# Kernel optimization log

Hardware: AMD Instinct MI355X
Metric: run time of the kernel (lower is better)

Reference implementation:

```python
import jax, jax.numpy as jnp
from jax import lax

D_MODEL = 1024
BATCH = 4
SEQ = 8192
DEPTH = 2

GRID_W = 64
CTX_LEN = 256
HEAD_DIM = 64
N_GROUPS = 4
GROUP_HEADS = D_MODEL // HEAD_DIM // N_GROUPS
GROUP_W = GROUP_HEADS * HEAD_DIM
N_KV = 2
KV_W = N_KV * HEAD_DIM
WINDOW = 128
BLOCK = 128
RET_CHUNK = 128
D_FF = ((8 * D_MODEL // 3 + 255) // 256) * 256
W_RANK = 64
A_RANK = 64
G_RANK = 128
ROPE_BASE = 10000.0
RMS_EPS = 1e-6
GN_EPS = 64e-5
DECAY_SCALE = 0.6065306597126334
N_MOD = 9
PROJ_SIZES = (GROUP_W, KV_W, KV_W,
              GROUP_W, KV_W, KV_W,
              GROUP_W, GROUP_W, GROUP_W, GROUP_W, GROUP_W,
              3 * GROUP_W, G_RANK, W_RANK, W_RANK, A_RANK, A_RANK)
PROJ_COLS = sum(PROJ_SIZES)
RWKV_MIX = 3 * GROUP_W + W_RANK + A_RANK


def rms_norm(x, g):
    xf = x.astype(jnp.float32)
    y = xf * lax.rsqrt(jnp.mean(xf * xf, -1, keepdims=True) + RMS_EPS)
    return (y * g.astype(jnp.float32)).astype(x.dtype)


def head_norm(y, g, b=None):
    yf = y.astype(jnp.float32)
    mu = jnp.mean(yf, -1, keepdims=True)
    yn = (yf - mu) * lax.rsqrt(jnp.mean(jnp.square(yf - mu), -1, keepdims=True) + GN_EPS)
    yn = yn.reshape(y.shape[:-2] + (y.shape[-2] * y.shape[-1],)) * g
    return yn if b is None else yn + b


def modulate(h, shift, scale):
    return h * (1.0 + scale) + shift


def swiglu(h, w_in, w_out):
    u = h @ w_in
    return (jax.nn.silu(u[..., :D_FF]) * u[..., D_FF:]) @ w_out


def heads(t):
    return t.reshape(t.shape[:-1] + (t.shape[-1] // HEAD_DIM, HEAD_DIM))


def flip(t):
    return jnp.flip(t, axis=1)


def split_cols(p):
    out, o = [], 0
    for s in PROJ_SIZES:
        out.append(p[..., o:o + s])
        o += s
    return out


def rope_cos_sin(pos, dim):
    inv = 1.0 / (ROPE_BASE ** (jnp.arange(0, dim, 2, dtype=jnp.float32) / dim))
    ang = pos.astype(jnp.float32)[:, None] * inv[None, :]
    return jnp.cos(ang), jnp.sin(ang)


def apply_rope(x, cos, sin):
    half = x.shape[-1] // 2
    xf = x.astype(jnp.float32)
    x1, x2 = xf[..., :half], xf[..., half:]
    c, s = cos[None, :, None, :], sin[None, :, None, :]
    return jnp.concatenate([x1 * c - x2 * s, x2 * c + x1 * s], -1).astype(x.dtype)


def apply_axial_rope(x, rope_row, rope_col):
    half = x.shape[-1] // 2
    return jnp.concatenate([apply_rope(x[..., :half], *rope_row), apply_rope(x[..., half:], *rope_col)], -1)


def dense_attn(q, k, v, sink=None):
    b_, tq, h, hd = q.shape
    g = h // N_KV
    qg = q.reshape(b_, tq, N_KV, g, hd)
    s = jnp.einsum('bqkgd,bskd->bkgqs', qg, k).astype(jnp.float32) * hd ** -0.5
    if sink is not None:
        sk = jnp.broadcast_to(sink.reshape(N_KV, g)[None, :, :, None, None].astype(jnp.float32), s.shape[:-1] + (1,))
        s = jnp.concatenate([s, sk], -1)
    p = jax.nn.softmax(s, axis=-1)[..., :k.shape[1]]
    o = jnp.einsum('bkgqs,bskd->bqkgd', p.astype(v.dtype), v)
    return o.reshape(b_, tq, h * hd)


def window_attn_latent(q, k, v, kc, vc, sink):
    b_, n, h, hd = q.shape
    nb = n // BLOCK
    g = h // N_KV
    qb = q.reshape(b_, nb, BLOCK, N_KV, g, hd)

    def band(t):
        tp = jnp.pad(t, ((0, 0), (BLOCK, BLOCK), (0, 0), (0, 0))).reshape(b_, nb + 2, BLOCK, N_KV, hd)
        return jnp.concatenate([tp[:, :-2], tp[:, 1:-1], tp[:, 2:]], axis=2)

    kw, vw = band(k), band(v)
    scale = hd ** -0.5
    s_win = jnp.einsum('bnqkgd,bnskd->bnkgqs', qb, kw).astype(jnp.float32) * scale
    s_ctx = jnp.einsum('bnqkgd,bskd->bnkgqs', qb, kc).astype(jnp.float32) * scale
    qpos = jnp.arange(nb)[:, None, None] * BLOCK + jnp.arange(BLOCK)[None, :, None]
    kpos = jnp.arange(nb)[:, None, None] * BLOCK - BLOCK + jnp.arange(3 * BLOCK)[None, None, :]
    valid = (jnp.abs(kpos - qpos) <= WINDOW) & (kpos >= 0) & (kpos < n)
    s_win = jnp.where(valid[None, :, None, None], s_win, -jnp.inf)
    sk = jnp.broadcast_to(sink.reshape(N_KV, g)[None, None, :, :, None, None].astype(jnp.float32), s_ctx.shape[:-1] + (1,))
    p = jax.nn.softmax(jnp.concatenate([s_win, s_ctx, sk], -1), axis=-1)
    w3 = 3 * BLOCK
    o = (jnp.einsum('bnkgqs,bnskd->bnqkgd', p[..., :w3].astype(v.dtype), vw)
         + jnp.einsum('bnkgqs,bskd->bnqkgd', p[..., w3:w3 + kc.shape[1]].astype(vc.dtype), vc))
    return o.reshape(b_, n, h * hd)


def global_attn_latent(q, k_all, v_all):
    b_, n, h, hd = q.shape
    nb = n // BLOCK
    qb = jnp.moveaxis(q.reshape(b_, nb, BLOCK, h, hd), 1, 0)
    ob = lax.map(lambda qi: dense_attn(qi, k_all, v_all), qb)
    return jnp.moveaxis(ob, 0, 1).reshape(b_, n, h * hd)


def retention_chunked(q, k, v, log_gamma, s0):
    b_, t, h, dk = q.shape
    c = RET_CHUNK
    nc = t // c
    qc = q.astype(jnp.float32).reshape(b_, nc, c, h, dk)
    kc = k.astype(jnp.float32).reshape(b_, nc, c, h, dk)
    vc = v.astype(jnp.float32).reshape(b_, nc, c, h, -1)
    idx = jnp.arange(c, dtype=jnp.float32)
    rel = idx[:, None] - idx[None, :]
    d_intra = jnp.where(rel[None] >= 0, jnp.exp(jnp.maximum(rel, 0.0)[None] * log_gamma[:, None, None]), 0.0)
    att = jnp.einsum('bnihd,bnjhd->bnhij', qc, kc) * d_intra[None, None]
    o_intra = jnp.einsum('bnhij,bnjhe->bnihe', att, vc)
    k_w = jnp.exp((c - 1 - idx)[None, :] * log_gamma[:, None])
    u = jnp.einsum('bnjhd,hj,bnjhe->nbhde', kc, k_w, vc)
    chunk_decay = jnp.exp(c * log_gamma)[None, :, None, None]

    def step(s, u_n):
        return chunk_decay * s + u_n, s

    s_final, s_prev = lax.scan(step, s0, u)
    q_w = jnp.exp((idx + 1)[None, :] * log_gamma[:, None])
    o_cross = jnp.einsum('bnihd,hi,nbhde->bnihe', qc, q_w, s_prev)
    return (o_intra + o_cross).reshape(b_, t, h, -1), s_final


def token_shift(z, reverse):
    if reverse:
        return jnp.pad(z[:, 1:], ((0, 0), (0, 1), (0, 0)))
    return jnp.pad(z[:, :-1], ((0, 0), (1, 0), (0, 0)))


def rwkv7_scan(r, w, k, v, a, b, s0, reverse):
    def step(s, inp):
        r_t, w_t, k_t, v_t, a_t, b_t = inp
        sa = jnp.einsum('bhij,bhj->bhi', s, a_t)
        s = s * w_t[:, :, None, :] + sa[..., None] * b_t[:, :, None, :] + v_t[..., None] * k_t[:, :, None, :]
        return s, jnp.einsum('bhij,bhj->bhi', s, r_t)

    xs = tuple(jnp.moveaxis(t, 1, 0) for t in (r, w, k, v, a, b))
    s_final, y = lax.scan(step, s0, xs, reverse=reverse)
    return jnp.moveaxis(y, 0, 1), s_final


def rwkv7_direction(rkv, w_low, a_low, s0, reverse, mu, w0, w2, a0, a2, rho, k_k, k_a, ln_g, ln_b):
    z = jnp.concatenate([rkv, w_low, a_low], -1).astype(jnp.float32)
    z = z + mu * (token_shift(z, reverse) - z)
    r, k, v = z[..., :GROUP_W], z[..., GROUP_W:2 * GROUP_W], z[..., 2 * GROUP_W:3 * GROUP_W]
    w_in_ = z[..., 3 * GROUP_W:3 * GROUP_W + W_RANK]
    a_in = z[..., 3 * GROUP_W + W_RANK:]
    decay = jnp.exp(-DECAY_SCALE * jax.nn.sigmoid(w0 + jnp.tanh(w_in_) @ w2))
    a = jax.nn.sigmoid(a0 + a_in @ a2)
    kk = heads(k * k_k)
    kk = kk / jnp.maximum(jnp.sqrt(jnp.sum(kk * kk, -1, keepdims=True)), 1e-12)
    k_t = k * (1.0 + (a - 1.0) * k_a)
    r_h, k_h, v_h = heads(r), heads(k_t), heads(v)
    y, s_final = rwkv7_scan(r_h, heads(decay), k_h, v_h, -kk, kk * heads(a), s0, reverse)
    bonus = jnp.sum(r_h * k_h * rho, -1, keepdims=True) * v_h
    y = head_norm(y, ln_g, ln_b) + bonus.reshape(bonus.shape[:2] + (GROUP_W,))
    return y, s_final


def mixer(h, hc, w_in_l, w_out_l, sink, qk_g, ret_g, mu, w0, w2, a0, a2, rho, k_k, k_a, g2, ln_g, ln_b,
          rope_row, rope_col, rope_seq, log_gamma, need_ctx_out):
    (qa, ka, va, qb, kb, vb, qr, kr, vr, grf, grb, rkv, gd, wdf, wdb, adf, adb) = split_cols(h @ w_in_l)
    (cqa, cka, cva, cqb, ckb, cvb, cqr, ckr, cvr, cgrf, cgrb, crkv, cgd, cwdf, cwdb, cadf, cadb) = split_cols(hc @ w_in_l)
    b_ = h.shape[0]
    cka_h, cva_h = heads(cka), heads(cva)
    out_a = window_attn_latent(apply_axial_rope(heads(qa), rope_row, rope_col),
                               apply_axial_rope(heads(ka), rope_row, rope_col), heads(va), cka_h, cva_h, sink)
    ckb_h, cvb_h = rms_norm(heads(ckb), qk_g[1]), heads(cvb)
    qb_h = apply_axial_rope(rms_norm(heads(qb), qk_g[0]), rope_row, rope_col)
    kb_h = apply_axial_rope(rms_norm(heads(kb), qk_g[1]), rope_row, rope_col)
    out_b = global_attn_latent(qb_h, jnp.concatenate([kb_h, ckb_h], 1), jnp.concatenate([heads(vb), cvb_h], 1))
    zeros = jnp.zeros((b_, GROUP_HEADS, HEAD_DIM, HEAD_DIM), jnp.float32)
    k_scale = HEAD_DIM ** -0.5
    cq_r, ck_r, cv_r = heads(cqr), heads(ckr) * k_scale, heads(cvr)
    oc_f, sc_f = retention_chunked(cq_r, ck_r, cv_r, log_gamma, zeros)
    oc_b, sc_b = retention_chunked(flip(cq_r), flip(ck_r), flip(cv_r), log_gamma, zeros)
    q_r = apply_rope(heads(qr), *rope_seq)
    k_r = apply_rope(heads(kr), *rope_seq) * k_scale
    v_r = heads(vr)
    o_f, _ = retention_chunked(q_r, k_r, v_r, log_gamma, sc_f)
    o_b, _ = retention_chunked(flip(q_r), flip(k_r), flip(v_r), log_gamma, sc_b)
    out_c = head_norm(o_f, ret_g) * jax.nn.silu(grf) + head_norm(flip(o_b), ret_g) * jax.nn.silu(grb)
    yc_f, sdc_f = rwkv7_direction(crkv, cwdf, cadf, zeros, False, mu[0], w0[0], w2[0], a0[0], a2[0], rho[0], k_k, k_a, ln_g, ln_b)
    yc_b, sdc_b = rwkv7_direction(crkv, cwdb, cadb, zeros, True, mu[1], w0[1], w2[1], a0[1], a2[1], rho[1], k_k, k_a, ln_g, ln_b)
    y_f, _ = rwkv7_direction(rkv, wdf, adf, sdc_f, False, mu[0], w0[0], w2[0], a0[0], a2[0], rho[0], k_k, k_a, ln_g, ln_b)
    y_b, _ = rwkv7_direction(rkv, wdb, adb, sdc_b, True, mu[1], w0[1], w2[1], a0[1], a2[1], rho[1], k_k, k_a, ln_g, ln_b)
    out_d = (y_f + y_b) * (jax.nn.sigmoid(gd) @ g2)
    dt = h.dtype
# ... rest of the reference not shown
```

## Files before the change

### kernel.hip

```cpp
#include <hip/hip_runtime.h>
#include <hip/hip_bf16.h>
#include <hip/hip_cooperative_groups.h>
#include <cstdio>
namespace cg = cooperative_groups;

#ifndef MULTI_LAUNCH
#define MULTI_LAUNCH 0
#endif

typedef unsigned short u16;
using bf16x8 = __attribute__((ext_vector_type(8))) short;
using bf16x4 = __attribute__((ext_vector_type(4))) short;
using f32x4 = __attribute__((ext_vector_type(4))) float;

constexpr int D = 1024;
constexpr int TLAT = 32768;
constexpr int TCTX = 1024;
constexpr int TALL = TLAT + TCTX;
constexpr int SEQ = 8192;
constexpr int CTXL = 256;
constexpr int STOT = SEQ + CTXL;
constexpr int DFF = 2816;
constexpr int PC = 3456;
constexpr int P2C = 1664;
constexpr int NMOD = 9 * D;
constexpr float LOG2E = 1.4426950408889634f;
constexpr float RMS_EPS = 1e-6f;
constexpr float GN_EPS = 64e-5f;

constexpr size_t MiB = 1ull << 20;
constexpr size_t OFF_WFFI = 0;
constexpr size_t OFF_WFFO = 22 * MiB;
constexpr size_t OFF_WIN = 33 * MiB;
constexpr size_t OFF_WOUT = OFF_WIN + 27 * MiB / 4;
constexpr size_t OFF_MOD = OFF_WOUT + 2 * MiB;
constexpr size_t OFF_BAR = OFF_MOD + 384 * 1024;
constexpr size_t OFF_QCTR = OFF_MOD + 400 * 1024;
constexpr size_t OFF_CUTAB = OFF_QCTR + 256;
constexpr size_t OFF_ROPE = OFF_MOD + MiB / 2;
constexpr size_t OFF_XC = OFF_ROPE + 5 * MiB / 2;
constexpr size_t OFF_H = OFF_XC + 4 * MiB;
constexpr size_t OFF_P2 = OFF_H + 66 * MiB;
constexpr size_t OFF_BIG = OFF_P2 + 429 * MiB / 4;
constexpr size_t SZ_Q = (size_t)TALL * 256 * 2;
constexpr size_t SZ_KV2 = (size_t)4 * 2 * STOT * 64 * 2;
constexpr size_t SZ_KV4 = (size_t)4 * 4 * STOT * 64 * 2;
constexpr size_t OFF_QA = OFF_BIG;
constexpr size_t OFF_QB = OFF_QA + SZ_Q;
constexpr size_t OFF_KA = OFF_QB + SZ_Q;
constexpr size_t OFF_VA = OFF_KA + SZ_KV2;
constexpr size_t OFF_KB = OFF_VA + SZ_KV2;
constexpr size_t OFF_VB = OFF_KB + SZ_KV2;
constexpr size_t OFF_R0 = OFF_VB + SZ_KV2;
constexpr size_t OFF_QR = OFF_R0;
constexpr size_t OFF_KR = OFF_QR + SZ_Q;
constexpr size_t OFF_VR = OFF_KR + SZ_KV4;
constexpr size_t OFF_U = OFF_VR + SZ_KV4;
constexpr size_t OFF_SP = OFF_U + (size_t)16 * 66 * 2 * 4096 * 4;
constexpr size_t OFF_PREP = OFF_R0;
constexpr size_t WS_END = OFF_PREP + (size_t)32 * STOT * 384 * 2;
constexpr int YCOL0 = 768, YCOL1 = 1408;
static_assert(WS_END <= 512 * MiB, "workspace overflow");
static_assert(OFF_SP + (size_t)16 * 66 * 2 * 4096 * 2 <= 512 * MiB, "workspace overflow");
static_assert(OFF_P2 + (size_t)TALL * DFF * 2 <= 512 * MiB, "act overflow");

struct Params {
  const float *x, *c, *ctx, *c_ctx, *w_mod, *b_mod, *norm_g, *ffn_w_in, *ffn_w_out, *w_in, *w_out, *attn_sink, *qk_g,
      *ret_g, *mu, *w0, *w2, *a0, *a2, *rho, *k_k, *k_a, *g2, *ln_g, *ln_b, *final_g;
  float* out;
  unsigned char* ws;
};

__device__ __forceinline__ int TIDX() { int t = threadIdx.x; asm volatile("" : "+v"(t)); return t & 255; }
__device__ __forceinline__ int BIDX() { int t = blockIdx.x; asm volatile("" : "+s"(t)); return t; }
typedef float f32x2_t __attribute__((ext_vector_type(2)));
typedef __bf16 bf16x2_t __attribute__((ext_vector_type(2)));
__device__ __forceinline__ unsigned pk2bf(float a, float b) {
  f32x2_t v = {a, b};
  return __builtin_bit_cast(unsigned, __builtin_convertvector(v, bf16x2_t));
}
__device__ __forceinline__ u16 f2bf(float f) { return (u16)(pk2bf(f, 0.f) & 0xffffu); }
__device__ __forceinline__ float bf2f(u16 h) { return __uint_as_float(((unsigned)h) << 16); }
__device__ __forceinline__ float sigmoidf_(float x) { return __builtin_amdgcn_rcpf(1.f + __expf(-x)); }
__device__ __forceinline__ float siluf_(float x) { return x * __builtin_amdgcn_rcpf(1.f + __expf(-x)); }
__device__ __forceinline__ float tanhf_(float x) { return 1.f - 2.f * __builtin_amdgcn_rcpf(__expf(2.f * x) + 1.f); }
template <int CTRL>
__device__ __forceinline__ float dpp_f(float x) {
  return __builtin_bit_cast(float, __builtin_amdgcn_update_dpp(0, __builtin_bit_cast(int, x), CTRL, 0xf, 0xf, true));
}
__device__ __forceinline__ float row16_sum(float x) {
  x += dpp_f<0xB1>(x);
  x += dpp_f<0x4E>(x);
  x += dpp_f<0x141>(x);
  x += dpp_f<0x140>(x);
  return x;
}
__device__ __forceinline__ float wave_sum(float x) {
  x = row16_sum(x);
  x += __builtin_bit_cast(float, __builtin_amdgcn_update_dpp(0, __builtin_bit_cast(int, x), 0x142, 0xa, 0xf, false));
  x += __builtin_bit_cast(float, __builtin_amdgcn_update_dpp(0, __builtin_bit_cast(int, x), 0x143, 0xc, 0xf, false));
  return __builtin_bit_cast(float, __builtin_amdgcn_readlane(__builtin_bit_cast(int, x), 63));
}
__device__ __forceinline__ void row16_sum2(float& a, float& b) {
  a += dpp_f<0xB1>(a);  b += dpp_f<0xB1>(b);
  a += dpp_f<0x4E>(a);  b += dpp_f<0x4E>(b);
  a += dpp_f<0x141>(a); b += dpp_f<0x141>(b);
  a += dpp_f<0x140>(a); b += dpp_f<0x140>(b);
}
__device__ __forceinline__ bf16x4 pack4(float a, float b, float c, float d) {
  uint2 u = make_uint2(pk2bf(a, b), pk2bf(c, d));
  return __builtin_bit_cast(bf16x4, u);
}
__device__ __forceinline__ bf16x8 cat8(bf16x4 a, bf16x4 b) {
  bf16x8 r;
  r[0] = a[0]; r[1] = a[1]; r[2] = a[2]; r[3] = a[3]; r[4] = b[0]; r[5] = b[1]; r[6] = b[2]; r[7] = b[3];
  return r;
}
__device__ __forceinline__ const float* rrow(const float* lat, const float* cx, int r) {
  return r < TLAT ? lat + (size_t)r * D : cx + (size_t)(r - TLAT) * D;
}
__device__ __forceinline__ float* wrow(float* lat, float* cx, int r) {
  return r < TLAT ? lat + (size_t)r * D : cx + (size_t)(r - TLAT) * D;
}
__device__ __forceinline__ int mod_index(int r) { return r < TLAT ? (r >> 13) : 4; }
__device__ __forceinline__ void row_bpos(int r, int& b, int& pos) {
  if (r < TLAT) { b = r >> 13; pos = r & 8191; }
  else { int rc = r - TLAT; b = rc >> 8; pos = SEQ + (rc & 255); }
}
__device__ __forceinline__ int bpos_row(int b, int pos) {
  return pos < SEQ ? b * SEQ + pos : TLAT + b * CTXL + (pos - SEQ);
}


#define XB_TMO      128
#define XB_XCNT(j)  (256  + 64 * (j))
#define XB_XSUB(j)  (1280 + 64 * (j))
#define XB_XGEN(j)  (2304 + 64 * (j))
#define XB_TOP      3328
#define XB_TOPGEN   3392
#define XCD_BAR_WORDS 3456
#define XB_SPIN_CAP (1u << 18)
#define LAS __attribute__((address_space(3)))
__device__ __forceinline__ unsigned xb_ld(unsigned* p) { return __hip_atomic_load(p, __ATOMIC_RELAXED, __HIP_MEMORY_SCOPE_AGENT); }
__device__ __forceinline__ unsigned xb_add(unsigned* p, unsigned v) { return __hip_atomic_fetch_add(p, v, __ATOMIC_RELAXED, __HIP_MEMORY_SCOPE_AGENT); }
__device__ __forceinline__ unsigned xb_xcc_id() { return (unsigned)__builtin_amdgcn_s_getreg((3 << 11) | 20) & 0xFu; }
#define XB_SPIN(cond, bar) do { unsigned _sp = 0; while (cond) { __builtin_amdgcn_s_sleep(1); \
    if ((++_sp & 255u) == 0u) { if (xb_ld(&(bar)[XB_TMO])) break; if (_sp > XB_SPIN_CAP) { atomicAdd(&(bar)[XB_TMO], 1u); break; } } } } while (0)
struct XcdBarrier { unsigned* bar; unsigned x; volatile LAS unsigned* st; };
__device__ __forceinline__ XcdBarrier xcd_barrier_post(unsigned* bar, volatile LAS unsigned* st) {
  XcdBarrier b; b.bar = bar; b.x = xb_xcc_id(); b.st = st;
  if (threadIdx.x == 0) (void)xb_add(&bar[XB_XCNT(b.x)], 1u);
  return b;
}
__device__ __forceinline__ void xcd_barrier_complete(unsigned* bar, unsigned x, unsigned& nloc, unsigned& nx) {
  const unsigned G = gridDim.x * gridDim.y * gridDim.z;
  unsigned sum, cnt, mine, sp = 0u;
  for (;;) {
    sum = 0u; cnt = 0u; mine = 0u;
#pragma unroll
    for (unsigned j = 0; j < 16; ++j) { const unsigned c = xb_ld(&bar[XB_XCNT(j)]); sum += c; cnt += (c > 0u) ? 1u : 0u; mine = (j == x) ? c : mine; }
    if (sum == G) break;
    __builtin_amdgcn_s_sleep(1);
    if ((++sp & 255u) == 0u) { if (xb_ld(&bar[XB_TMO])) break; if (sp > XB_SPIN_CAP) { atomicAdd(&bar[XB_TMO], 1u); break; } }
  }
  nloc = mine > 0u ? mine : 1u; nx = cnt > 0u ? cnt : 1u;
}
__device__ __forceinline__ void xcd_barrier(const XcdBarrier& b) {
  asm volatile("s_waitcnt vmcnt(0)" ::: "memory");
  __syncthreads();
  if (threadIdx.x == 0) {
    unsigned* bar = b.bar;
    __builtin_amdgcn_s_waitcnt(0);
    unsigned nloc = b.st[0], nx = b.st[1];
    if (nloc == 0u) { xcd_barrier_complete(bar, b.x, nloc, nx); b.st[0] = nloc; b.st[1] = nx; }
    const unsigned old = xb_add(&bar[XB_XSUB(b.x)], 1u);
    const unsigned gen = old / nloc;
    if (old + 1u == (gen + 1u) * nloc) {
      __builtin_amdgcn_fence(__ATOMIC_RELEASE, "agent");
      asm volatile("s_waitcnt vmcnt(0)" ::: "memory");
      const unsigned og = xb_add(&bar[XB_TOP], 1u);
      const unsigned tg = og / nx;
      if (og + 1u == (tg + 1u) * nx) xb_add(&bar[XB_TOPGEN], 1u);
      else XB_SPIN(xb_ld(&bar[XB_TOPGEN]) == tg, bar);
      __builtin_amdgcn_fence(__ATOMIC_ACQUIRE, "agent");
      xb_add(&bar[XB_XGEN(b.x)], 1u);
      asm volatile("s_waitcnt vmcnt(0)" ::: "memory");
    } else {
      XB_SPIN(xb_ld(&bar[XB_XGEN(b.x)]) == gen, bar);
      __builtin_amdgcn_fence(__ATOMIC_ACQUIRE, "agent");
      asm volatile("s_waitcnt vmcnt(0)" ::: "memory");
    }
  }
  __syncthreads();
}

__device__ __forceinline__ void convert_weights(const Params& p, int layer, unsigned char* smem) {
  const int tid = TIDX();
  const int nb = gridDim.x, bid = BIDX();
  {
    float* tile = (float*)smem;
    constexpr int N_FFI = 2 * 16 * 88, N_FFO = 2 * 44 * 16, N_WIN = 16 * 54, N_WOUT = 16 * 16;
    for (int item = bid; item < N_FFI + N_FFO + N_WIN + N_WOUT; item += nb) {
      const float* src; u16* dst; int K, N, kt, nt; bool perm = false;
      int it = item;
      if (it < N_FFI) {
        int f = it / (16 * 88); it %= (16 * 88);
        K = 1024; N = 5632; kt = it / 88; nt = it % 88; perm = true;
        src = p.ffn_w_in + (size_t)(layer * 2 + f) * 1024 * 5632;
        dst = (u16*)(p.ws + OFF_WFFI) + (size_t)f * 5632 * 1024;
      } else if (it < N_FFI + N_FFO) {
        it -= N_FFI;
        int f = it / (44 * 16); it %= (44 * 16);
        K = 2816; N = 1024; kt = it / 16; nt = it % 16;
        src = p.ffn_w_out + (size_t)(layer * 2 + f) * 2816 * 1024;
        dst = (u16*)(p.ws + OFF_WFFO) + (size_t)f * 1024 * 2816;
      } else if (it < N_FFI + N_FFO + N_WIN) {
        it -= N_FFI + N_FFO;
        K = 1024; N = 3456; kt = it / 54; nt = it % 54;
        src = p.w_in + (size_t)layer * 1024 * 3456;
        dst = (u16*)(p.ws + OFF_WIN);
      } else {
        it -= N_FFI + N_FFO + N_WIN;
        K = 1024; N = 1024; kt = it / 16; nt = it % 16;
        src = p.w_out + (size_t)layer * 1024 * 1024;
        dst = (u16*)(p.ws + OFF_WOUT);
      }
      __syncthreads();
      {
        const int r = tid >> 4, c4 = tid & 15;
        int np = nt * 64 + c4 * 4;
        int scol = np;
        if (perm) {
          int blk = np >> 7, sub = (np & 127) >> 4, i = np & 15;
          scol = ((sub & 1) ? DFF : 0) + blk * 64 + (sub >> 1) * 16 + i;
        }
#pragma unroll
        for (int ps = 0; ps < 4; ++ps) {
          int k = kt * 64 + ps * 16 + r;
          float4 v = *(const float4*)(src + (size_t)k * N + scol);
          float* tp = tile + (ps * 16 + r) * 65 + c4 * 4;
          tp[0] = v.x; tp[1] = v.y; tp[2] = v.z; tp[3] = v.w;
        }
      }
      __syncthreads();
      {
        const int n = tid >> 2, kq = tid & 3;
        bf16x8 o0, o1;
#pragma unroll
        for (int i = 0; i < 8; ++i) {
          o0[i] = (short)f2bf(tile[(kq * 16 + i) * 65 + n]);
          o1[i] = (short)f2bf(tile[(kq * 16 + 8 + i) * 65 + n]);
        }
        u16* dp = dst + (size_t)(nt * 64 + n) * K + kt * 64 + kq * 16;
        *(bf16x8*)dp = o0;
        *(bf16x8*)(dp + 8) = o1;
// ... 580 lines not shown
      else { t0 = qt - 2 < 0 ? 0 : qt - 2; t1 = qt + 3 > 128 ? 128 : qt + 3; }
    } else {
      qt = ii & 3; kvh = (ii >> 2) & 1; b = ii >> 3;
      qrow0 = TLAT + b * CTXL + qt * 64; qpos0 = 0; t0 = 0; t1 = 0;
    }
    attn_item(isB ? QB : QA, isB ? KB : KA, isB ? VB : VA, concat, isB ? 256 : 0, b, kvh, qrow0, qpos0, t0, t1, 128, 132,
              (!isB) && (!isctx), isB ? nullptr : sink, smem);
  }
}

__device__ __forceinline__ void phase_retscan(const Params& p) {
  const float* U = (const float*)(p.ws + OFF_U);
  u16* SP = (u16*)(p.ws + OFF_SP);
  for (int gid = BIDX() * 256 + TIDX(); gid < 16 * 2 * 4096; gid += gridDim.x * 256) {
    int e = gid & 4095, dir = (gid >> 12) & 1, bh = gid >> 13;
    float g128 = exp2f(128.f * ret_lg(bh & 3));
    float S = 0.f;
#pragma unroll 1
    for (int n0 = 0; n0 < 66; n0 += 11) {
      float u[11];
      size_t offs[11];
#pragma unroll
      for (int k = 0; k < 11; ++k) {
        int n = n0 + k;
        int c = dir == 0 ? (n < 2 ? 64 + n : n - 2) : 65 - n;
        offs[k] = (((size_t)bh * 66 + c) * 2 + dir) * 4096 + e;
        u[k] = U[offs[k]];
      }
#pragma unroll
      for (int k = 0; k < 11; ++k) {
        SP[offs[k]] = f2bf(S);
        S = g128 * S + u[k];
      }
    }
  }
}

__device__ __forceinline__ void retout_item(const Params& p, int l, int bh, int c, unsigned char* smem) {
  const int tid = TIDX(), w = tid >> 6, lane = tid & 63, fr = lane & 15, fq = lane >> 4;
  const int b = bh >> 2, h = bh & 3;
  const u16* QR = (const u16*)(p.ws + OFF_QR);
  const u16* KR = (const u16*)(p.ws + OFF_KR) + (size_t)bh * STOT * 64;
  const u16* VR = (const u16*)(p.ws + OFF_VR) + (size_t)bh * 64 * STOT;
  const u16* SP = (const u16*)(p.ws + OFF_SP) + ((size_t)bh * 66 + c) * 2 * 4096;
  const u16* P2 = (const u16*)(p.ws + OFF_P2);
  u16* concat = (u16*)(p.ws + OFF_H);
  const int pos0 = c < 64 ? c * 128 : SEQ + (c - 64) * 128;
  const int row0 = bpos_row(b, pos0);
  u16* Kc = (u16*)smem;
  u16* Vs = Kc + 128 * 72;
  __syncthreads();
#pragma unroll
  for (int ps = 0; ps < 4; ++ps) {
    int idx = tid + ps * 256;
    int r = idx >> 3, ch = idx & 7;
    *(bf16x8*)(Kc + r * 72 + ch * 8) = *(const bf16x8*)(KR + (size_t)(pos0 + r) * 64 + ch * 8);
    int d = idx >> 4, c16 = idx & 15;
    *(bf16x8*)(Vs + d * 136 + c16 * 8) = *(const bf16x8*)(VR + (size_t)d * STOT + pos0 + c16 * 8);
  }
  __syncthreads();
  const float lg = ret_lg(h);
#pragma unroll 1
  for (int qg = 0; qg < 2; ++qg) {
    const int i = w * 32 + qg * 16 + fr;
    const int row = row0 + i;
    bf16x8 qf[2];
#pragma unroll
    for (int ks = 0; ks < 2; ++ks) qf[ks] = *(const bf16x8*)(QR + (size_t)row * 256 + h * 64 + ks * 32 + fq * 8);
    f32x4 s[8];
#pragma unroll
    for (int sub = 0; sub < 8; ++sub) {
      s[sub] = f32x4{0.f, 0.f, 0.f, 0.f};
#pragma unroll
      for (int ks = 0; ks < 2; ++ks) {
        bf16x8 a = *(const bf16x8*)(Kc + (sub * 16 + fr) * 72 + ks * 32 + fq * 8);
        s[sub] = __builtin_amdgcn_mfma_f32_16x16x32_bf16(a, qf[ks], s[sub], 0, 0, 0);
      }
    }
    float res[4][4];
#pragma unroll
    for (int dt = 0; dt < 4; ++dt)
#pragma unroll
      for (int j = 0; j < 4; ++j) res[dt][j] = 0.f;
#pragma unroll 1
    for (int dir = 0; dir < 2; ++dir) {
      f32x4 O[4];
      const float qw = dir == 0 ? __builtin_amdgcn_exp2f(lg * (float)(i + 1)) : __builtin_amdgcn_exp2f(lg * (float)(128 - i));
#pragma unroll
      for (int dt = 0; dt < 4; ++dt) {
        O[dt] = f32x4{0.f, 0.f, 0.f, 0.f};
#pragma unroll
        for (int ks = 0; ks < 2; ++ks) {
          bf16x8 a = *(const bf16x8*)(SP + dir * 4096 + (dt * 16 + fr) * 64 + ks * 32 + fq * 8);
          O[dt] = __builtin_amdgcn_mfma_f32_16x16x32_bf16(a, qf[ks], O[dt], 0, 0, 0);
        }
        O[dt] *= qw;
      }
      int fqo = fq;
      asm volatile("" : "+v"(fqo));
#pragma unroll
      for (int ks = 0; ks < 4; ++ks) {
        float pv[8];
#pragma unroll
        for (int e = 0; e < 8; ++e) {
          const int sub = 2 * ks + (e >> 2), j = e & 3;
          const int jk = sub * 16 + fqo * 4 + j;
          const int dd = dir == 0 ? i - jk : jk - i;
          pv[e] = dd >= 0 ? s[sub][j] * __builtin_amdgcn_exp2f(lg * (float)dd) : 0.f;
        }
        bf16x8 pb = cat8(pack4(pv[0], pv[1], pv[2], pv[3]), pack4(pv[4], pv[5], pv[6], pv[7]));
#pragma unroll
        for (int dt = 0; dt < 4; ++dt) {
          const u16* vp = Vs + (dt * 16 + fr) * 136 + ks * 32 + fq * 4;
          bf16x8 va = cat8(*(const bf16x4*)vp, *(const bf16x4*)(vp + 16));
          O[dt] = __builtin_amdgcn_mfma_f32_16x16x32_bf16(va, pb, O[dt], 0, 0, 0);
        }
      }
      float sm = 0.f;
#pragma unroll
      for (int dt = 0; dt < 4; ++dt)
#pragma unroll
        for (int j = 0; j < 4; ++j) sm += O[dt][j];
      sm += __shfl_xor(sm, 16); sm += __shfl_xor(sm, 32);
      const float mu = sm * (1.f / 64.f);
      float vs = 0.f;
#pragma unroll
      for (int dt = 0; dt < 4; ++dt)
#pragma unroll
        for (int j = 0; j < 4; ++j) { float dlt = O[dt][j] - mu; vs += dlt * dlt; }
      vs += __shfl_xor(vs, 16); vs += __shfl_xor(vs, 32);
      const float rstd = rsqrtf(vs * (1.f / 64.f) + GN_EPS);
#pragma unroll
      for (int dt = 0; dt < 4; ++dt) {
        const int d = dt * 16 + fq * 4;
        bf16x4 gt = *(const bf16x4*)(P2 + (size_t)row * P2C + dir * 256 + h * 64 + d);
        float4 rg = *(const float4*)(p.ret_g + (size_t)l * 256 + h * 64 + d);
        res[dt][0] += (O[dt][0] - mu) * rstd * rg.x * siluf_(bf2f((u16)gt[0]));
        res[dt][1] += (O[dt][1] - mu) * rstd * rg.y * siluf_(bf2f((u16)gt[1]));
        res[dt][2] += (O[dt][2] - mu) * rstd * rg.z * siluf_(bf2f((u16)gt[2]));
        res[dt][3] += (O[dt][3] - mu) * rstd * rg.w * siluf_(bf2f((u16)gt[3]));
      }
    }
#pragma unroll
    for (int dt = 0; dt < 4; ++dt)
      *(bf16x4*)(concat + (size_t)row * D + 512 + h * 64 + dt * 16 + fq * 4) = pack4(res[dt][0], res[dt][1], res[dt][2], res[dt][3]);
  }
}

__device__ __forceinline__ void phase_retout(const Params& p, int l, unsigned char* smem) {
  for (int item = BIDX(); item < 16 * 66; item += gridDim.x) retout_item(p, l, item / 66, item % 66, smem);
}

__device__ __forceinline__ void phase_wprep(const Params& p, int l, unsigned char* smem) {
  const int tid = TIDX(), lane = tid & 63, h = tid >> 6;
  const u16* P2 = (const u16*)(p.ws + OFF_P2);
  u16* prep = (u16*)(p.ws + OFF_PREP);
  float* twT = (float*)smem;
  float* amT = twT + 64 * 32;
  for (int item = BIDX(); item < (TALL / 32) * 2; item += gridDim.x) {
    const int dir = item & 1, row0 = (item >> 1) * 32;
    const float* mu = p.mu + ((size_t)l * 2 + dir) * 896;
    __syncthreads();
    {
      const int tok = tid >> 3, e0 = (tid & 7) * 8;
      const int row = row0 + tok;
      int b, pos;
      row_bpos(row, b, pos);
      bool has;
      int nrow;
      if (dir == 0) { has = (pos != 0) && (pos != SEQ); nrow = row - 1; }
      else { has = (pos != SEQ - 1) && (pos != STOT - 1); nrow = row + 1; }
      const u16* cw = P2 + (size_t)row * P2C + 1408 + dir * 64 + e0;
      const u16* ca = P2 + (size_t)row * P2C + 1536 + dir * 64 + e0;
      bf16x8 zw = *(const bf16x8*)cw, za = *(const bf16x8*)ca;
      bf16x8 sw = zw, sa = za;
      if (has) {
        sw = *(const bf16x8*)(P2 + (size_t)nrow * P2C + 1408 + dir * 64 + e0);
        sa = *(const bf16x8*)(P2 + (size_t)nrow * P2C + 1536 + dir * 64 + e0);
      }
#pragma unroll
      for (int e = 0; e < 8; ++e) {
        float z = bf2f((u16)zw[e]), zs = has ? bf2f((u16)sw[e]) : 0.f;
        float m = mu[768 + e0 + e];
        twT[(e0 + e) * 32 + tok] = tanhf_(z + m * (zs - z));
        float z2 = bf2f((u16)za[e]), zs2 = has ? bf2f((u16)sa[e]) : 0.f;
        float m2 = mu[832 + e0 + e];
        amT[(e0 + e) * 32 + tok] = z2 + m2 * (zs2 - z2);
      }
    }
    __syncthreads();
    const int col = tid;
    float accw[32], acca[32];
#pragma unroll
    for (int t = 0; t < 32; ++t) { accw[t] = 0.f; acca[t] = 0.f; }
    const float* w2 = p.w2 + ((size_t)l * 2 + dir) * 64 * 256 + col;
    const float* a2 = p.a2 + ((size_t)l * 2 + dir) * 64 * 256 + col;
    for (int kq = 0; kq < 64; ++kq) {
      float wv = w2[kq * 256], av = a2[kq * 256];
#pragma unroll
      for (int t4 = 0; t4 < 8; ++t4) {
        float4 a = *(const float4*)(twT + kq * 32 + t4 * 4);
        float4 bq = *(const float4*)(amT + kq * 32 + t4 * 4);
        accw[t4 * 4 + 0] += a.x * wv; accw[t4 * 4 + 1] += a.y * wv; accw[t4 * 4 + 2] += a.z * wv; accw[t4 * 4 + 3] += a.w * wv;
        acca[t4 * 4 + 0] += bq.x * av; acca[t4 * 4 + 1] += bq.y * av; acca[t4 * 4 + 2] += bq.z * av; acca[t4 * 4 + 3] += bq.w * av;
      }
    }
    const float w0v = p.w0[((size_t)l * 2 + dir) * 256 + col], a0v = p.a0[((size_t)l * 2 + dir) * 256 + col];
    const float kkv = p.k_k[(size_t)l * 256 + col], kav = p.k_a[(size_t)l * 256 + col];
    const float mur = mu[col], muk = mu[256 + col], muv = mu[512 + col];
#pragma unroll
    for (int t = 0; t < 32; ++t) {
      const int row = row0 + t;
      int b, pos;
      row_bpos(row, b, pos);
      bool has;
      int nrow;
      if (dir == 0) { has = (pos != 0) && (pos != SEQ); nrow = row - 1; }
      else { has = (pos != SEQ - 1) && (pos != STOT - 1); nrow = row + 1; }
      const u16* cp = P2 + (size_t)row * P2C + 512 + col;
      const u16* np = P2 + (size_t)(has ? nrow : row) * P2C + 512 + col;
      float zr = bf2f(cp[0]), zk = bf2f(cp[256]), zv = bf2f(cp[512]);
      float sr = has ? bf2f(np[0]) : 0.f, sk = has ? bf2f(np[256]) : 0.f, sv = has ? bf2f(np[512]) : 0.f;
      float r = zr + mur * (sr - zr), k = zk + muk * (sk - zk), v = zv + muv * (sv - zv);
      float lw2 = -0.6065306597126334f * sigmoidf_(w0v + accw[t]) * LOG2E;
      float av = sigmoidf_(a0v + acca[t]);
      float kkr = k * kkv;
      float ss = wave_sum(kkr * kkr);
      float kk = kkr * rsqrtf(fmaxf(ss, 1e-24f));
      float kt = k * (1.f + (av - 1.f) * kav);
      u16* dp = prep + (((size_t)(b * 4 + h) * 2 + dir) * STOT + pos) * 384 + lane;
      dp[0] = f2bf(lw2); dp[64] = f2bf(kt); dp[128] = f2bf(kk); dp[192] = f2bf(kk * av); dp[256] = f2bf(r); dp[320] = f2bf(v);
    }
  }
}

typedef float f32x2 __attribute__((ext_vector_type(2)));
__device__ __forceinline__ void wscan_item(const Params& p, int item, unsigned char* smem) {
  const int tid = TIDX(), w = tid >> 6, lane = tid & 63;
  const int jl4 = (lane & 15) * 4, rsub = lane >> 4;
  const u16* prep = (const u16*)(p.ws + OFF_PREP);
  u16* P2w = (u16*)(p.ws + OFF_P2);
  float* bufs = (float*)smem;
  {
    const int rq = item & 3, seq = item >> 2;
    const int dir = seq & 1, h = (seq >> 1) & 3, b = seq >> 3;
    const int irow = rq * 16 + w * 4 + rsub;
    const u16* base = prep + (size_t)seq * STOT * 384;
    uint4 lreg[3];
    auto gload = [&](int ch) {
#pragma unroll
      for (int ps = 0; ps < 3; ++ps) {
        int q = tid + ps * 256;
        int sidx = q / 48, within = q % 48;
        int n = ch * 16 + sidx;
        int pos = dir == 0 ? (n < CTXL ? SEQ + n : n - CTXL) : (STOT - 1 - n);
        lreg[ps] = *(const uint4*)(base + (size_t)pos * 384 + within * 8);
      }
    };
    auto lstore = [&](int buf) {
#pragma unroll
      for (int ps = 0; ps < 3; ++ps) {
        int q = tid + ps * 256;
        int sidx = q / 48, within = q % 48;
        float* dp = bufs + buf * 6144 + sidx * 384 + within * 8;
        uint4 u = lreg[ps];
        float4 lo = make_float4(__uint_as_float(u.x << 16), __uint_as_float(u.x & 0xffff0000u), __uint_as_float(u.y << 16), __uint_as_float(u.y & 0xffff0000u));
        float4 hi = make_float4(__uint_as_float(u.z << 16), __uint_as_float(u.z & 0xffff0000u), __uint_as_float(u.w << 16), __uint_as_float(u.w & 0xffff0000u));
        if (within < 8) {
          lo.x = __builtin_amdgcn_exp2f(lo.x); lo.y = __builtin_amdgcn_exp2f(lo.y); lo.z = __builtin_amdgcn_exp2f(lo.z); lo.w = __builtin_amdgcn_exp2f(lo.w);
          hi.x = __builtin_amdgcn_exp2f(hi.x); hi.y = __builtin_amdgcn_exp2f(hi.y); hi.z = __builtin_amdgcn_exp2f(hi.z); hi.w = __builtin_amdgcn_exp2f(hi.w);
        }
        *(float4*)dp = lo;
        *(float4*)(dp + 4) = hi;
      }
    };
    f32x2 S01 = {0.f, 0.f}, S23 = {0.f, 0.f};
    __syncthreads();
    gload(0);
    lstore(0);
    __syncthreads();
    constexpr int NCH = STOT / 16;
    for (int ch = 0; ch < NCH; ++ch) {
      if (ch + 1 < NCH) gload(ch + 1);
      const float* bp = bufs + (ch & 1) * 6144;
      const int n0 = ch * 16;
      const int pos0 = dir == 0 ? (n0 < CTXL ? SEQ + n0 : n0 - CTXL) : (STOT - 1 - n0);
      u16* yp = P2w + (size_t)bpos_row(b, pos0) * P2C + (dir == 0 ? YCOL0 : YCOL1) + h * 64 + irow;
      const int ystride = dir == 0 ? P2C : -P2C;
      float4 Wq[3], Kq[3], Nq[3], Bq[3], Rq[3];
      float Vq[3];
#define SCAN_LD(slot, st)                                        \
      do {                                                         \
        const float* sp_ = bp + (st) * 384;                        \
        Wq[slot] = *(const float4*)(sp_ + jl4);                    \
        Kq[slot] = *(const float4*)(sp_ + 64 + jl4);               \
        Nq[slot] = *(const float4*)(sp_ + 128 + jl4);              \
        Bq[slot] = *(const float4*)(sp_ + 192 + jl4);              \
        Rq[slot] = *(const float4*)(sp_ + 256 + jl4);              \
        Vq[slot] = sp_[320 + irow];                                \
      } while (0)
      SCAN_LD(0, 0);
      SCAN_LD(1, 1);
      SCAN_LD(2, 2);
      float ypart = 0.f;
#pragma unroll
      for (int s = 0; s < 16; ++s) {
        const int sl = s % 3;
        const float4 wv = Wq[sl], kt = Kq[sl], kk = Nq[sl], bb = Bq[sl], rr = Rq[sl];
        const float v = Vq[sl];
        if (s + 3 < 16) SCAN_LD(sl, s + 3);
        const f32x2 vv = {v, v};
        f32x2 A01 = S01 * f32x2{wv.x, wv.y} + vv * f32x2{kt.x, kt.y};
        f32x2 A23 = S23 * f32x2{wv.z, wv.w} + vv * f32x2{kt.z, kt.w};
        f32x2 pp = S01 * f32x2{kk.x, kk.y} + S23 * f32x2{kk.z, kk.w};
        float sa = pp.x + pp.y;
        float yprev = ypart;
        row16_sum2(sa, yprev);
        if (s > 0) { if ((lane & 15) == 0) yp[(s - 1) * ystride] = f2bf(yprev); }
        const f32x2 nsa = {-sa, -sa};
        S01 = nsa * f32x2{bb.x, bb.y} + A01;
        S23 = nsa * f32x2{bb.z, bb.w} + A23;
        f32x2 yy = S01 * f32x2{rr.x, rr.y} + S23 * f32x2{rr.z, rr.w};
        ypart = yy.x + yy.y;
      }
      {
        float ylast = row16_sum(ypart);
        if ((lane & 15) == 0) yp[15 * ystride] = f2bf(ylast);
      }
#undef SCAN_LD
      if (ch + 1 < NCH) lstore((ch + 1) & 1);
      __syncthreads();
    }
  }
}

__device__ __forceinline__ void phase_scan_attn(const Params& p, int l, unsigned char* smem) {
  const int G = gridDim.x, tid = TIDX(), bid = BIDX();
  if (G > 128 && G <= 2048) {
    int* keys = (int*)smem;
    int* red = keys + 2048;
    const int* cutab = (const int*)(p.ws + OFF_CUTAB);
    __syncthreads();
    for (int i = tid; i < G; i += 256) keys[i] = cutab[i];
    if (tid == 0) { red[0] = 0; red[1] = 0; }
    __syncthreads();
    for (int i = 128 + tid; i < G; i += 256) {
      const int ki = keys[i];
      bool m = false;
      for (int j = 0; j < 128; ++j) m = m || (keys[j] == ki);
      if (!m) atomicAdd(&red[0], 1);
      if (m && i == bid) red[1] = 1;
    }
    __syncthreads();
    const int eligible = red[0], mine = red[1];
    __syncthreads();
    if (bid < 128) {
      __builtin_amdgcn_s_setprio(3);
      wscan_item(p, bid, smem);
      __builtin_amdgcn_s_setprio(0);
    } else if (eligible < 64 || !mine) {
      attn_worker(p, l, smem);
    }
  } else {
    for (int item = bid; item < 128; item += G) wscan_item(p, item, smem);
    attn_worker(p, l, smem);
  }
}

__device__ __forceinline__ float half8_sum(float x) {
  x += dpp_f<0xB1>(x);
  x += dpp_f<0x4E>(x);
  x += dpp_f<0x141>(x);
  return x;
}
__device__ __forceinline__ void phase_wfin(const Params& p, int l, unsigned char* smem) {
  const int tid = TIDX(), col = tid;
  const u16* P2 = (const u16*)(p.ws + OFF_P2);
  const u16* prep = (const u16*)(p.ws + OFF_PREP);
  u16* concat = (u16*)(p.ws + OFF_H);
  float* sgT = (float*)smem;
  float* gateL = sgT + 128 * 16;
  const float* g2 = p.g2 + (size_t)l * 128 * 256 + col;
  const int j = tid & 31, tsub = tid >> 5, head = j >> 3, c8 = (j & 7) * 8, ch0 = head * 64 + c8;
  float lng[8], lnb[8], rho[2][8];
#pragma unroll
  for (int e = 0; e < 8; ++e) {
    lng[e] = p.ln_g[(size_t)l * 256 + ch0 + e];
    lnb[e] = p.ln_b[(size_t)l * 256 + ch0 + e];
    rho[0][e] = p.rho[((size_t)l * 2 + 0) * 256 + ch0 + e];
    rho[1][e] = p.rho[((size_t)l * 2 + 1) * 256 + ch0 + e];
  }
  for (int item = BIDX(); item < TALL / 16; item += gridDim.x) {
    const int row0 = item * 16;
    __syncthreads();
    {
      const int tok = tid >> 4, k0 = (tid & 15) * 8;
      bf16x8 g = *(const bf16x8*)(P2 + (size_t)(row0 + tok) * P2C + 1280 + k0);
#pragma unroll
      for (int e = 0; e < 8; ++e) sgT[(k0 + e) * 16 + tok] = sigmoidf_(bf2f((u16)g[e]));
    }
    __syncthreads();
    float acc[16];
#pragma unroll
    for (int t = 0; t < 16; ++t) acc[t] = 0.f;
    for (int k = 0; k < 128; ++k) {
      float gv = g2[k * 256];
#pragma unroll
      for (int t4 = 0; t4 < 4; ++t4) {
        float4 a = *(const float4*)(sgT + k * 16 + t4 * 4);
        acc[t4 * 4 + 0] += a.x * gv; acc[t4 * 4 + 1] += a.y * gv; acc[t4 * 4 + 2] += a.z * gv; acc[t4 * 4 + 3] += a.w * gv;
      }
    }
#pragma unroll
    for (int t = 0; t < 16; ++t) gateL[t * 256 + col] = acc[t];
    __syncthreads();
#pragma unroll
    for (int pass = 0; pass < 2; ++pass) {
      const int tok = pass * 8 + tsub, row = row0 + tok;
      int b, pos;
      row_bpos(row, b, pos);
      float tot[8];
#pragma unroll
      for (int e = 0; e < 8; ++e) tot[e] = 0.f;
#pragma unroll
      for (int dir = 0; dir < 2; ++dir) {
        const bf16x8 y8 = *(const bf16x8*)(P2 + (size_t)row * P2C + (dir == 0 ? YCOL0 : YCOL1) + ch0);
        const u16* pp = prep + (((size_t)(b * 4 + head) * 2 + dir) * STOT + pos) * 384 + c8;
        const bf16x8 kt8 = *(const bf16x8*)(pp + 64), r8 = *(const bf16x8*)(pp + 256), v8 = *(const bf16x8*)(pp + 320);
        float y[8], s1 = 0.f, s3 = 0.f;
#pragma unroll
        for (int e = 0; e < 8; ++e) {
          y[e] = bf2f((u16)y8[e]);
          s1 += y[e];
          s3 += bf2f((u16)r8[e]) * bf2f((u16)kt8[e]) * rho[dir][e];
        }
        s1 = half8_sum(s1);
        s3 = half8_sum(s3);
        const float mu = s1 * (1.f / 64.f);
        float s2 = 0.f;
#pragma unroll
        for (int e = 0; e < 8; ++e) { y[e] -= mu; s2 += y[e] * y[e]; }
        s2 = half8_sum(s2);
        const float rstd = rsqrtf(s2 * (1.f / 64.f) + GN_EPS);
#pragma unroll
        for (int e = 0; e < 8; ++e) tot[e] += y[e] * rstd * lng[e] + lnb[e] + s3 * bf2f((u16)v8[e]);
      }
      const float4 g0 = *(const float4*)(gateL + tok * 256 + ch0), g1 = *(const float4*)(gateL + tok * 256 + ch0 + 4);
      bf16x8 o = cat8(pack4(tot[0] * g0.x, tot[1] * g0.y, tot[2] * g0.z, tot[3] * g0.w),
                      pack4(tot[4] * g1.x, tot[5] * g1.y, tot[6] * g1.z, tot[7] * g1.w));
      *(bf16x8*)(concat + (size_t)row * D + 768 + ch0) = o;
    }
  }
}

constexpr int N_PHASES = 1 + 2 * 16 + 1;
__device__ __forceinline__ void run_phase(const Params& p, int ph, unsigned char* smem) {
  if (ph == 0) { phase_init(p, smem); return; }
  if (ph == N_PHASES - 1) { phase_final_norm(p); return; }
  const int l = (ph - 1) / 16, s = (ph - 1) % 16;
  float* xc = (float*)(p.ws + OFF_XC);
  const float* lat_in = (l == 0 && s < 3) ? p.x : p.out;
  const float* cx_in = (l == 0 && s < 3) ? p.ctx : xc;
  const u16* H = (const u16*)(p.ws + OFF_H);
  const u16* ACT = (const u16*)(p.ws + OFF_P2);
  switch (s) {
    case 0: phase_norm(p, l, 0, lat_in, cx_in); break;
    case 1: phase_ffn_in(p, l, 0, smem); break;
    case 2: phase_resid_gemm(p, l, ACT, (const u16*)(p.ws + OFF_WFFO) + (size_t)0 * 1024 * DFF, DFF, 2, 0.5f, lat_in, cx_in, p.out, xc, smem); break;
    case 3: phase_norm(p, l, 1, p.out, xc); break;
    case 4: phase_inproj(p, l, smem); break;
    case 5: phase_retU(p, smem); break;
    case 6: phase_retscan(p); break;
    case 7: phase_retout(p, l, smem); break;
    case 8: phase_wprep(p, l, smem); break;
    case 9: phase_scan_attn(p, l, smem); break;
    case 10: phase_wfin(p, l, smem); break;
    case 11: phase_resid_gemm(p, l, H, (const u16*)(p.ws + OFF_WOUT), 1024, 5, 1.0f, p.out, xc, p.out, xc, smem); break;
    case 12: phase_norm(p, l, 2, p.out, xc); break;
    case 13: phase_ffn_in(p, l, 1, smem); break;
    case 14: phase_resid_gemm(p, l, ACT, (const u16*)(p.ws + OFF_WFFO) + (size_t)1 * 1024 * DFF, DFF, 8, 0.5f, p.out, xc, p.out, xc, smem); break;
    default: if (l == 0) convert_weights(p, 1, smem); break;
  }
}

#if MULTI_LAUNCH
__global__ void __launch_bounds__(256, 2) k_phase(Params p, int ph) {
  __shared__ __attribute__((aligned(16))) unsigned char smem[49152];
  run_phase(p, ph, smem);
}
#else
constexpr int SMEM_BYTES = 65536;
__global__ void __launch_bounds__(256, 2) k_mega(Params p) {
  __shared__ __attribute__((aligned(16))) unsigned char smem[SMEM_BYTES];
  cg::grid_group grid = cg::this_grid();
  volatile LAS unsigned* st = (volatile LAS unsigned*)(smem + SMEM_BYTES - 16);
  if (threadIdx.x == 0) { st[0] = 0u; st[1] = 0u; }
  __syncthreads();
  {
    unsigned* bw = (unsigned*)(p.ws + OFF_BAR);
    for (int i = blockIdx.x * 256 + threadIdx.x; i < XCD_BAR_WORDS; i += gridDim.x * 256) bw[i] = 0u;
  }
  grid.sync();
  XcdBarrier xb = xcd_barrier_post((unsigned*)(p.ws + OFF_BAR), st);
  run_phase(p, 0, smem);
  xcd_barrier(xb);
#pragma unroll 1
  for (int l = 0; l < 2; ++l) {
#pragma unroll 1
    for (int s = 0; s < 16 - l; ++s) {
      run_phase(p, 1 + l * 16 + s, smem);
      xcd_barrier(xb);
#ifdef PROBE_REPEAT
      if ((PROBE_REPEAT >> s) & 1) {
        run_phase(p, 1 + l * 16 + s, smem);
        xcd_barrier(xb);
      }
#endif
    }
  }
  run_phase(p, N_PHASES - 1, smem);
}
#endif

extern "C" void kernel_launch(void* const* d_in, const int* in_sizes, int n_in, void* d_out, int out_size, void* d_ws,
                              size_t ws_size, hipStream_t stream) {
  Params p{};
  const float** pp = (const float**)&p;
// ... 24 lines not shown
```

Baseline: 8.514 ms.

## Restructure RWKV prep phase with LDS staging and vectorized 8-channel epilogue

The RWKV preparation phase now handles 16 tokens per work item instead of 32, and splits its epilogue into two stages. The low-rank decay and in-context-rate projections are written to shared memory. A second pass then maps each thread to 8 contiguous channels of one token, using 16-byte bf16x8 loads and stores in place of scalar per-column accesses. The per-token key L2 normalization uses an 8-lane DPP reduction instead of a full-wave reduction with readlane. This targets uncoalesced 2-byte global traffic and the serialized reductions, at the cost of more shared memory, an extra barrier, and twice as many work items.

```diff
diff --git a/kernel.hip b/kernel.hip
--- a/kernel.hip
+++ b/kernel.hip
@@ -101,6 +101,12 @@
   x += __builtin_bit_cast(float, __builtin_amdgcn_update_dpp(0, __builtin_bit_cast(int, x), 0x143, 0xc, 0xf, false));
   return __builtin_bit_cast(float, __builtin_amdgcn_readlane(__builtin_bit_cast(int, x), 63));
 }
+__device__ __forceinline__ float half8_sum(float x) {
+  x += dpp_f<0xB1>(x);
+  x += dpp_f<0x4E>(x);
+  x += dpp_f<0x141>(x);
+  return x;
+}
 __device__ __forceinline__ void row16_sum2(float& a, float& b) {
   a += dpp_f<0xB1>(a);  b += dpp_f<0xB1>(b);
   a += dpp_f<0x4E>(a);  b += dpp_f<0x4E>(b);
@@ -987,17 +993,23 @@
 }
 
 __device__ __forceinline__ void phase_wprep(const Params& p, int l, unsigned char* smem) {
-  const int tid = TIDX(), lane = tid & 63, h = tid >> 6;
+  const int tid = TIDX(), col = tid;
   const u16* P2 = (const u16*)(p.ws + OFF_P2);
   u16* prep = (u16*)(p.ws + OFF_PREP);
   float* twT = (float*)smem;
-  float* amT = twT + 64 * 32;
-  for (int item = BIDX(); item < (TALL / 32) * 2; item += gridDim.x) {
-    const int dir = item & 1, row0 = (item >> 1) * 32;
+  float* amT = twT + 64 * 16;
+  float* outW = amT + 64 * 16;
+  float* outA = outW + 16 * 256;
+  const int j = tid & 31, tsub = tid >> 5, head = j >> 3, c8 = (j & 7) * 8, ch0 = head * 64 + c8;
+  float kkv[8], kav[8];
+#pragma unroll
+  for (int e = 0; e < 8; ++e) { kkv[e] = p.k_k[(size_t)l * 256 + ch0 + e]; kav[e] = p.k_a[(size_t)l * 256 + ch0 + e]; }
+  for (int item = BIDX(); item < (TALL / 16) * 2; item += gridDim.x) {
+    const int dir = item & 1, row0 = (item >> 1) * 16;
     const float* mu = p.mu + ((size_t)l * 2 + dir) * 896;
     __syncthreads();
     {
-      const int tok = tid >> 3, e0 = (tid & 7) * 8;
+      const int tok = tid >> 4, e0 = (tid & 15) * 4;
       const int row = row0 + tok;
       int b, pos;
       row_bpos(row, b, pos);
@@ -1005,66 +1017,91 @@
       int nrow;
       if (dir == 0) { has = (pos != 0) && (pos != SEQ); nrow = row - 1; }
       else { has = (pos != SEQ - 1) && (pos != STOT - 1); nrow = row + 1; }
-      const u16* cw = P2 + (size_t)row * P2C + 1408 + dir * 64 + e0;
-      const u16* ca = P2 + (size_t)row * P2C + 1536 + dir * 64 + e0;
-      bf16x8 zw = *(const bf16x8*)cw, za = *(const bf16x8*)ca;
-      bf16x8 sw = zw, sa = za;
-      if (has) {
-        sw = *(const bf16x8*)(P2 + (size_t)nrow * P2C + 1408 + dir * 64 + e0);
-        sa = *(const bf16x8*)(P2 + (size_t)nrow * P2C + 1536 + dir * 64 + e0);
-      }
-#pragma unroll
-      for (int e = 0; e < 8; ++e) {
+      const int srow = has ? nrow : row;
+      bf16x4 zw = *(const bf16x4*)(P2 + (size_t)row * P2C + 1408 + dir * 64 + e0);
+      bf16x4 za = *(const bf16x4*)(P2 + (size_t)row * P2C + 1536 + dir * 64 + e0);
+      bf16x4 sw = *(const bf16x4*)(P2 + (size_t)srow * P2C + 1408 + dir * 64 + e0);
+      bf16x4 sa = *(const bf16x4*)(P2 + (size_t)srow * P2C + 1536 + dir * 64 + e0);
+#pragma unroll
+      for (int e = 0; e < 4; ++e) {
         float z = bf2f((u16)zw[e]), zs = has ? bf2f((u16)sw[e]) : 0.f;
-        float m = mu[768 + e0 + e];
-        twT[(e0 + e) * 32 + tok] = tanhf_(z + m * (zs - z));
+        twT[(e0 + e) * 16 + tok] = tanhf_(z + mu[768 + e0 + e] * (zs - z));
         float z2 = bf2f((u16)za[e]), zs2 = has ? bf2f((u16)sa[e]) : 0.f;
-        float m2 = mu[832 + e0 + e];
-        amT[(e0 + e) * 32 + tok] = z2 + m2 * (zs2 - z2);
-      }
-    }
-    __syncthreads();
-    const int col = tid;
-    float accw[32], acca[32];
-#pragma unroll
-    for (int t = 0; t < 32; ++t) { accw[t] = 0.f; acca[t] = 0.f; }
-    const float* w2 = p.w2 + ((size_t)l * 2 + dir) * 64 * 256 + col;
-    const float* a2 = p.a2 + ((size_t)l * 2 + dir) * 64 * 256 + col;
-    for (int kq = 0; kq < 64; ++kq) {
-      float wv = w2[kq * 256], av = a2[kq * 256];
-#pragma unroll
-      for (int t4 = 0; t4 < 8; ++t4) {
-        float4 a = *(const float4*)(twT + kq * 32 + t4 * 4);
-        float4 bq = *(const float4*)(amT + kq * 32 + t4 * 4);
-        accw[t4 * 4 + 0] += a.x * wv; accw[t4 * 4 + 1] += a.y * wv; accw[t4 * 4 + 2] += a.z * wv; accw[t4 * 4 + 3] += a.w * wv;
-        acca[t4 * 4 + 0] += bq.x * av; acca[t4 * 4 + 1] += bq.y * av; acca[t4 * 4 + 2] += bq.z * av; acca[t4 * 4 + 3] += bq.w * av;
-      }
-    }
-    const float w0v = p.w0[((size_t)l * 2 + dir) * 256 + col], a0v = p.a0[((size_t)l * 2 + dir) * 256 + col];
-    const float kkv = p.k_k[(size_t)l * 256 + col], kav = p.k_a[(size_t)l * 256 + col];
-    const float mur = mu[col], muk = mu[256 + col], muv = mu[512 + col];
-#pragma unroll
-    for (int t = 0; t < 32; ++t) {
-      const int row = row0 + t;
-      int b, pos;
-      row_bpos(row, b, pos);
-      bool has;
-      int nrow;
-      if (dir == 0) { has = (pos != 0) && (pos != SEQ); nrow = row - 1; }
-      else { has = (pos != SEQ - 1) && (pos != STOT - 1); nrow = row + 1; }
-      const u16* cp = P2 + (size_t)row * P2C + 512 + col;
-      const u16* np = P2 + (size_t)(has ? nrow : row) * P2C + 512 + col;
-      float zr = bf2f(cp[0]), zk = bf2f(cp[256]), zv = bf2f(cp[512]);
-      float sr = has ? bf2f(np[0]) : 0.f, sk = has ? bf2f(np[256]) : 0.f, sv = has ? bf2f(np[512]) : 0.f;
-      float r = zr + mur * (sr - zr), k = zk + muk * (sk - zk), v = zv + muv * (sv - zv);
-      float lw2 = -0.6065306597126334f * sigmoidf_(w0v + accw[t]) * LOG2E;
-      float av = sigmoidf_(a0v + acca[t]);
-      float kkr = k * kkv;
-      float ss = wave_sum(kkr * kkr);
-      float kk = kkr * rsqrtf(fmaxf(ss, 1e-24f));
-      float kt = k * (1.f + (av - 1.f) * kav);
-      u16* dp = prep + (((size_t)(b * 4 + h) * 2 + dir) * STOT + pos) * 384 + lane;
-      dp[0] = f2bf(lw2); dp[64] = f2bf(kt); dp[128] = f2bf(kk); dp[192] = f2bf(kk * av); dp[256] = f2bf(r); dp[320] = f2bf(v);
+        amT[(e0 + e) * 16 + tok] = z2 + mu[832 + e0 + e] * (zs2 - z2);
+      }
+    }
+    __syncthreads();
+    {
+      float accw[16], acca[16];
+#pragma unroll
+      for (int t = 0; t < 16; ++t) { accw[t] = 0.f; acca[t] = 0.f; }
+      const float* w2 = p.w2 + ((size_t)l * 2 + dir) * 64 * 256 + col;
+      const float* a2 = p.a2 + ((size_t)l * 2 + dir) * 64 * 256 + col;
+      for (int kq = 0; kq < 64; ++kq) {
+        float wv = w2[kq * 256], av = a2[kq * 256];
+#pragma unroll
+        for (int t4 = 0; t4 < 4; ++t4) {
+          float4 a = *(const float4*)(twT + kq * 16 + t4 * 4);
+          float4 bq = *(const float4*)(amT + kq * 16 + t4 * 4);
+          accw[t4 * 4 + 0] += a.x * wv; accw[t4 * 4 + 1] += a.y * wv; accw[t4 * 4 + 2] += a.z * wv; accw[t4 * 4 + 3] += a.w * wv;
+          acca[t4 * 4 + 0] += bq.x * av; acca[t4 * 4 + 1] += bq.y * av; acca[t4 * 4 + 2] += bq.z * av; acca[t4 * 4 + 3] += bq.w * av;
+        }
+      }
+      const float w0v = p.w0[((size_t)l * 2 + dir) * 256 + col], a0v = p.a0[((size_t)l * 2 + dir) * 256 + col];
+#pragma unroll
+      for (int t = 0; t < 16; ++t) {
+        outW[t * 256 + col] = -0.6065306597126334f * sigmoidf_(w0v + accw[t]) * LOG2E;
+        outA[t * 256 + col] = sigmoidf_(a0v + acca[t]);
+      }
+    }
+    __syncthreads();
+    {
+      float mur[8], muk[8], muv[8];
+#pragma unroll
+      for (int e = 0; e < 8; ++e) { mur[e] = mu[ch0 + e]; muk[e] = mu[256 + ch0 + e]; muv[e] = mu[512 + ch0 + e]; }
+#pragma unroll
+      for (int pass = 0; pass < 2; ++pass) {
+        const int tok = pass * 8 + tsub, row = row0 + tok;
+        int b, pos;
+        row_bpos(row, b, pos);
+        bool has;
+        int nrow;
+        if (dir == 0) { has = (pos != 0) && (pos != SEQ); nrow = row - 1; }
+        else { has = (pos != SEQ - 1) && (pos != STOT - 1); nrow = row + 1; }
+        const u16* cp = P2 + (size_t)row * P2C + 512 + ch0;
+        const u16* np = P2 + (size_t)(has ? nrow : row) * P2C + 512 + ch0;
+        const bf16x8 zr8 = *(const bf16x8*)cp, zk8 = *(const bf16x8*)(cp + 256), zv8 = *(const bf16x8*)(cp + 512);
+        const bf16x8 sr8 = *(const bf16x8*)np, sk8 = *(const bf16x8*)(np + 256), sv8 = *(const bf16x8*)(np + 512);
+        const float4 lw0 = *(const float4*)(outW + tok * 256 + ch0), lw1 = *(const float4*)(outW + tok * 256 + ch0 + 4);
+        const float4 av0 = *(const float4*)(outA + tok * 256 + ch0), av1 = *(const float4*)(outA + tok * 256 + ch0 + 4);
+        const float lw[8] = {lw0.x, lw0.y, lw0.z, lw0.w, lw1.x, lw1.y, lw1.z, lw1.w};
+        const float av[8] = {av0.x, av0.y, av0.z, av0.w, av1.x, av1.y, av1.z, av1.w};
+        float r[8], k[8], v[8], kkr[8], ss = 0.f;
+#pragma unroll
+        for (int e = 0; e < 8; ++e) {
+          float zr = bf2f((u16)zr8[e]), zk = bf2f((u16)zk8[e]), zv = bf2f((u16)zv8[e]);
+          float sr = has ? bf2f((u16)sr8[e]) : 0.f, sk = has ? bf2f((u16)sk8[e]) : 0.f, sv = has ? bf2f((u16)sv8[e]) : 0.f;
+          r[e] = zr + mur[e] * (sr - zr); k[e] = zk + muk[e] * (sk - zk); v[e] = zv + muv[e] * (sv - zv);
+          kkr[e] = k[e] * kkv[e];
+          ss += kkr[e] * kkr[e];
+        }
+        ss = half8_sum(ss);
+        const float rs = rsqrtf(fmaxf(ss, 1e-24f));
+        float kt[8], kk[8], bb[8];
+#pragma unroll
+        for (int e = 0; e < 8; ++e) {
+          kk[e] = kkr[e] * rs;
+          kt[e] = k[e] * (1.f + (av[e] - 1.f) * kav[e]);
+          bb[e] = kk[e] * av[e];
+        }
+        u16* dp = prep + (((size_t)(b * 4 + head) * 2 + dir) * STOT + pos) * 384 + c8;
+        *(bf16x8*)(dp) = cat8(pack4(lw[0], lw[1], lw[2], lw[3]), pack4(lw[4], lw[5], lw[6], lw[7]));
+        *(bf16x8*)(dp + 64) = cat8(pack4(kt[0], kt[1], kt[2], kt[3]), pack4(kt[4], kt[5], kt[6], kt[7]));
+        *(bf16x8*)(dp + 128) = cat8(pack4(kk[0], kk[1], kk[2], kk[3]), pack4(kk[4], kk[5], kk[6], kk[7]));
+        *(bf16x8*)(dp + 192) = cat8(pack4(bb[0], bb[1], bb[2], bb[3]), pack4(bb[4], bb[5], bb[6], bb[7]));
+        *(bf16x8*)(dp + 256) = cat8(pack4(r[0], r[1], r[2], r[3]), pack4(r[4], r[5], r[6], r[7]));
+        *(bf16x8*)(dp + 320) = cat8(pack4(v[0], v[1], v[2], v[3]), pack4(v[4], v[5], v[6], v[7]));
+      }
     }
   }
 }
@@ -1202,12 +1239,6 @@
   }
 }
 
-__device__ __forceinline__ float half8_sum(float x) {
-  x += dpp_f<0xB1>(x);
-  x += dpp_f<0x4E>(x);
-  x += dpp_f<0x141>(x);
-  return x;
-}
 __device__ __forceinline__ void phase_wfin(const Params& p, int l, unsigned char* smem) {
   const int tid = TIDX(), col = tid;
   const u16* P2 = (const u16*)(p.ws + OFF_P2);
```

Result: no change. 8.394 ms (-1.4%).
